# Optimization experiments

Hardware: AMD Instinct MI355X
Metric: run time of the kernel (lower is better)

## Reference

```python
import math
import jax
import jax.numpy as jnp
from jax import lax

D_MODEL = 1024
BATCH = 8
SEQ = 4096
DEPTH = 4

GRID_W = 64
CTX_LEN = 256
D_MIX = D_MODEL
D_S5 = D_MIX // 2
S5_GROUP = 16
S5_GROUPS = D_S5 // S5_GROUP
S5_STATE = 64
D_LRU = D_MIX - D_S5
LRU_HEADS = 8
LRU_HEAD_DIM = D_LRU // LRU_HEADS
CONV_W = 4
CONV_LEFT = CONV_W // 2
LRU_C = 8.0
D_IN = D_S5 + 2 * D_LRU
D_FF = -(-(8 * D_MODEL) // (3 * 256)) * 256
N_DIR = 2
EPS = 1e-6


def rms_norm(x, g):
    xf = x.astype(jnp.float32)
    var = jnp.mean(xf * xf, axis=-1, keepdims=True)
    return (xf * lax.rsqrt(var + EPS)).astype(x.dtype) * g


def adaln(cond, w, b):
    m = (jax.nn.silu(cond) @ w + b)[..., None, :]
    return jnp.split(m, 6, axis=-1)


def to_col_major(t, rows):
    b, l, ch = t.shape
    return t.reshape(b, rows, GRID_W, ch).transpose(0, 2, 1, 3).reshape(b, l, ch)


def from_col_major(t, rows):
    b, l, ch = t.shape
    return t.reshape(b, GRID_W, rows, ch).transpose(0, 2, 1, 3).reshape(b, l, ch)


def _real_combine(left, right):
    a1, b1 = left
    a2, b2 = right
    return a1 * a2, a2 * b1 + b2


def _cplx_combine(left, right):
    ar1, ai1, br1, bi1 = left
    ar2, ai2, br2, bi2 = right
    return (ar2 * ar1 - ai2 * ai1,
            ar2 * ai1 + ai2 * ar1,
            ar2 * br1 - ai2 * bi1 + br2,
            ar2 * bi1 + ai2 * br1 + bi2)


def linear_scan(a, b, h0, reverse):
    if h0 is not None:
        edge = -1 if reverse else 0
        b = b.at[:, edge].add(a[:, edge] * h0)
    _, h = lax.associative_scan(_real_combine, (a, b), axis=1, reverse=reverse)
    return h


def s5_discretise(a_re, a_im, log_dt, b_re, b_im):
    dt = jnp.exp(log_dt)[:, None]
    mag = jnp.exp(a_re * dt)
    ab_re = mag * jnp.cos(a_im * dt)
    ab_im = mag * jnp.sin(a_im * dt)
    den = a_re * a_re + a_im * a_im
    nr = ab_re - 1.0
    f_re = (nr * a_re + ab_im * a_im) / den
    f_im = (ab_im * a_re - nr * a_im) / den
    bb_re = f_re[..., None] * b_re - f_im[..., None] * b_im
    bb_im = f_re[..., None] * b_im + f_im[..., None] * b_re
    return ab_re, ab_im, bb_re, bb_im


def s5_scan(u, disc, s0, reverse):
    ab_re, ab_im, bb_re, bb_im = disc
    b, l, _ = u.shape
    ug = u.reshape(b, l, S5_GROUPS, S5_GROUP)
    x_re = jnp.einsum('blgp,gnp->blgn', ug, bb_re)
    x_im = jnp.einsum('blgp,gnp->blgn', ug, bb_im)
    if s0 is not None:
        edge = -1 if reverse else 0
        s0_re, s0_im = s0
        x_re = x_re.at[:, edge].add(ab_re * s0_re - ab_im * s0_im)
        x_im = x_im.at[:, edge].add(ab_re * s0_im + ab_im * s0_re)
    a_re = jnp.broadcast_to(ab_re, (1, l) + ab_re.shape)
    a_im = jnp.broadcast_to(ab_im, (1, l) + ab_im.shape)
    _, _, s_re, s_im = lax.associative_scan(_cplx_combine, (a_re, a_im, x_re, x_im), axis=1, reverse=reverse)
    return s_re, s_im


def s5_readout(s_re, s_im, c_re, c_im):
    y = jnp.einsum('blgn,gpn->blgp', s_re, c_re) - jnp.einsum('blgn,gpn->blgp', s_im, c_im)
    b, l = y.shape[:2]
    return y.reshape(b, l, D_S5)


def s5_glu(y, w_glu, b_glu):
    y = jax.nn.gelu(y)
    return y * jax.nn.sigmoid(y @ w_glu + b_glu)


def centred_depthwise_conv(x, w, b):
    l = x.shape[1]
    xp = jnp.pad(x, ((0, 0), (CONV_LEFT, CONV_W - 1 - CONV_LEFT), (0, 0)))
    out = xp[:, 0:l] * w[0]
    for k in range(1, CONV_W):
        out = out + xp[:, k:k + l] * w[k]
    return out + b


def block_diag(x, w, b):
    xh = x.reshape(x.shape[:-1] + (LRU_HEADS, LRU_HEAD_DIM))
    return jnp.einsum('blhi,hij->blhj', xh, w).reshape(x.shape) + b


def rglru_coeffs(x, w_rg, b_rg, w_ig, b_ig, lam):
    r = jax.nn.sigmoid(block_diag(x, w_rg, b_rg))
    i = jax.nn.sigmoid(block_diag(x, w_ig, b_ig))
    log_a = -LRU_C * r * jax.nn.softplus(-lam)
    a = jnp.exp(log_a)
    mult = jnp.sqrt(-jnp.expm1(2.0 * log_a))
    return a, mult * (i * x)


def hybrid_mixer(h_lat, h_ctx, rows, need_ctx, w_in,
                 s5_a_re, s5_a_im, s5_log_dt, s5_b_re, s5_b_im, s5_c_re, s5_c_im, s5_d, s5_w_glu, s5_b_glu,
                 lru_conv_w, lru_conv_b, lru_w_rg, lru_b_rg, lru_w_ig, lru_b_ig, lru_lambda, w_out):
    split = [D_S5, D_S5 + D_LRU]
    u_lat, xr_lat, gr_lat = jnp.split(h_lat @ w_in, split, axis=-1)
    u_ctx, xr_ctx, gr_ctx = jnp.split(h_ctx @ w_in, split, axis=-1)

    ys_lat, ys_ctx = [s5_d * u_lat], [s5_d * u_ctx]
    for d, reverse in enumerate((False, True)):
        disc = s5_discretise(s5_a_re[d], s5_a_im[d], s5_log_dt[d], s5_b_re[d], s5_b_im[d])
        edge = 0 if reverse else -1
        sc_re, sc_im = s5_scan(u_ctx, disc, None, reverse)
        sl_re, sl_im = s5_scan(u_lat, disc, (sc_re[:, edge], sc_im[:, edge]), reverse)
        ys_lat.append(s5_readout(sl_re, sl_im, s5_c_re[d], s5_c_im[d]))
        if need_ctx:
            ys_ctx.append(s5_readout(sc_re, sc_im, s5_c_re[d], s5_c_im[d]))
    y_s5_lat = s5_glu(ys_lat[0] + ys_lat[1] + ys_lat[2], s5_w_glu, s5_b_glu)

    xc_lat = centred_depthwise_conv(to_col_major(xr_lat, rows), lru_conv_w, lru_conv_b)
    xc_ctx = centred_depthwise_conv(xr_ctx, lru_conv_w, lru_conv_b)
    hs_lat, hs_ctx = [], []
    for d, reverse in enumerate((False, True)):
        edge = 0 if reverse else -1
        a_c, b_c = rglru_coeffs(xc_ctx, lru_w_rg[d], lru_b_rg[d], lru_w_ig[d], lru_b_ig[d], lru_lambda[d])
        h_c = linear_scan(a_c, b_c, None, reverse)
        a_l, b_l = rglru_coeffs(xc_lat, lru_w_rg[d], lru_b_rg[d], lru_w_ig[d], lru_b_ig[d], lru_lambda[d])
        hs_lat.append(linear_scan(a_l, b_l, h_c[:, edge], reverse))
        hs_ctx.append(h_c)
    y_lru_lat = from_col_major(hs_lat[0] + hs_lat[1], rows) * jax.nn.gelu(gr_lat)
    out_lat = jnp.concatenate([y_s5_lat, y_lru_lat], axis=-1) @ w_out

    out_ctx = None
    if need_ctx:
        y_s5_ctx = s5_glu(ys_ctx[0] + ys_ctx[1] + ys_ctx[2], s5_w_glu, s5_b_glu)
        y_lru_ctx = (hs_ctx[0] + hs_ctx[1]) * jax.nn.gelu(gr_ctx)
        out_ctx = jnp.concatenate([y_s5_ctx, y_lru_ctx], axis=-1) @ w_out
    return out_lat, out_ctx


def swiglu(h, w_ffn_in, w_ffn_out):
    gate, up = jnp.split(h @ w_ffn_in, 2, axis=-1)
    return (jax.nn.silu(gate) * up) @ w_ffn_out


def setup_inputs(seed: int = 0) -> dict:
    key = jax.random.key(seed)
    ks = jax.random.split(key, 32)
    f32 = jnp.float32

    def nrm(k, shape, scale):
        return scale * jax.random.normal(k, shape, f32)

    L, G, N, P = DEPTH, S5_GROUPS, S5_STATE, S5_GROUP
    n_idx = jnp.arange(N, dtype=f32)
    a_pow_c = jax.random.uniform(ks[24], (L, N_DIR, D_LRU), f32, 0.9, 0.999)
    a0 = a_pow_c ** (1.0 / LRU_C)
    return {
        "x": nrm(ks[0], (BATCH, SEQ, D_MODEL), 1.0),
        "c": nrm(ks[1], (BATCH, D_MODEL), 1.0),
        "ctx": nrm(ks[2], (BATCH, CTX_LEN, D_MODEL), 1.0),
        "c_ctx": nrm(ks[3], (D_MODEL,), 1.0),
        "w_ada": nrm(ks[4], (L, D_MODEL, 6 * D_MODEL), D_MODEL ** -0.5),
        "b_ada": nrm(ks[5], (L, 6 * D_MODEL), 0.02),
        "norm_gains": 1.0 + nrm(ks[6], (L, 4, D_MODEL), 0.05),
        "w_in": nrm(ks[7], (L, D_MODEL, D_IN), D_MODEL ** -0.5),
        "s5_a_re": -0.5 + nrm(ks[8], (L, N_DIR, G, N), 0.01),
        "s5_a_im": math.pi * n_idx + nrm(ks[9], (L, N_DIR, G, N), 0.01),
        "s5_log_dt": jax.random.uniform(ks[10], (L, N_DIR, G), f32, math.log(1e-3), math.log(1e-1)),
        "s5_b_re": nrm(ks[11], (L, N_DIR, G, N, P), (2 * P) ** -0.5),
        "s5_b_im": nrm(ks[12], (L, N_DIR, G, N, P), (2 * P) ** -0.5),
        "s5_c_re": nrm(ks[13], (L, N_DIR, G, P, N), (2 * N) ** -0.5),
        "s5_c_im": nrm(ks[14], (L, N_DIR, G, P, N), (2 * N) ** -0.5),
        "s5_d": nrm(ks[15], (L, D_S5), 1.0),
        "s5_w_glu": nrm(ks[16], (L, D_S5, D_S5), D_S5 ** -0.5),
        "s5_b_glu": nrm(ks[17], (L, D_S5), 0.01),
        "lru_conv_w": nrm(ks[18], (L, CONV_W, D_LRU), CONV_W ** -0.5),
        "lru_conv_b": nrm(ks[19], (L, D_LRU), 0.01),
        "lru_w_rg": nrm(ks[20], (L, N_DIR, LRU_HEADS, LRU_HEAD_DIM, LRU_HEAD_DIM), LRU_HEAD_DIM ** -0.5),
        "lru_b_rg": nrm(ks[21], (L, N_DIR, D_LRU), 0.01),
        "lru_w_ig": nrm(ks[22], (L, N_DIR, LRU_HEADS, LRU_HEAD_DIM, LRU_HEAD_DIM), LRU_HEAD_DIM ** -0.5),
        "lru_b_ig": nrm(ks[23], (L, N_DIR, D_LRU), 0.01),
        "lru_lambda": jnp.log(a0) - jnp.log1p(-a0),
        "w_out": nrm(ks[25], (L, D_MIX, D_MODEL), D_MIX ** -0.5),
        "w_ffn_in": nrm(ks[26], (L, D_MODEL, 2 * D_FF), D_MODEL ** -0.5),
        "w_ffn_out": nrm(ks[27], (L, D_FF, D_MODEL), D_FF ** -0.5),
    }


def reference(x, c, ctx, c_ctx, w_ada, b_ada, norm_gains, w_in,
              s5_a_re, s5_a_im, s5_log_dt, s5_b_re, s5_b_im, s5_c_re, s5_c_im, s5_d, s5_w_glu, s5_b_glu,
              lru_conv_w, lru_conv_b, lru_w_rg, lru_b_rg, lru_w_ig, lru_b_ig, lru_lambda,
              w_out, w_ffn_in, w_ffn_out):
    rows = x.shape[1] // GRID_W
    for layer in range(DEPTH):
        need_ctx = layer < DEPTH - 1
        g_pre_mix, g_post_mix, g_pre_ffn, g_post_ffn = norm_gains[layer]
        sh1, sc1, gt1, sh2, sc2, gt2 = adaln(c, w_ada[layer], b_ada[layer])
        csh1, csc1, cgt1, csh2, csc2, cgt2 = adaln(c_ctx, w_ada[layer], b_ada[layer])

        h_lat = rms_norm(x, g_pre_mix) * (1.0 + sc1) + sh1
        h_ctx = rms_norm(ctx, g_pre_mix) * (1.0 + csc1) + csh1
        out_lat, out_ctx = hybrid_mixer(
            h_lat, h_ctx, rows, need_ctx, w_in[layer],
            s5_a_re[layer], s5_a_im[layer], s5_log_dt[layer], s5_b_re[layer], s5_b_im[layer],
            s5_c_re[layer], s5_c_im[layer], s5_d[layer], s5_w_glu[layer], s5_b_glu[layer],
            lru_conv_w[layer], lru_conv_b[layer], lru_w_rg[layer], lru_b_rg[layer],
            lru_w_ig[layer], lru_b_ig[layer], lru_lambda[layer], w_out[layer])
        x = x + gt1 * rms_norm(out_lat, g_post_mix)

        f_lat = swiglu(rms_norm(x, g_pre_ffn) * (1.0 + sc2) + sh2, w_ffn_in[layer], w_ffn_out[layer])
        x = x + gt2 * rms_norm(f_lat, g_post_ffn)

        if need_ctx:
            ctx = ctx + cgt1 * rms_norm(out_ctx, g_post_mix)
            f_ctx = swiglu(rms_norm(ctx, g_pre_ffn) * (1.0 + csc2) + csh2, w_ffn_in[layer], w_ffn_out[layer])
            ctx = ctx + cgt2 * rms_norm(f_ctx, g_post_ffn)
    return x
```

## Files before the change

kernel.hip:

```cpp
#include <hip/hip_runtime.h>
#include <hip/hip_cooperative_groups.h>
#include <cstdio>
namespace cg = cooperative_groups;

#define LAS __attribute__((address_space(3)))
#ifndef PM
#define PM 65535
#endif
typedef unsigned short bf16_t;
typedef short bf16x8 __attribute__((ext_vector_type(8)));
typedef float f32x4 __attribute__((ext_vector_type(4)));
typedef unsigned u32x4 __attribute__((ext_vector_type(4)));
typedef float f32x2 __attribute__((ext_vector_type(2)));

constexpr int D = 1024, NB = 8, SEQ = 4096, DEPTH = 4, CTXL = 256, POS = CTXL + SEQ, MTOK = NB * POS;
constexpr int DS5 = 512, NG = 32, DLRU = 512, NH = 8, DIN = 1536, DFF = 2816;
constexpr int TS = 32, SCH = POS / TS, MS = NB * SCH, MSP = 1280, K3 = 768, K1 = 512;
constexpr int LCH = 68;
constexpr float EPS = 1e-6f;
constexpr int LDS_BYTES = 147456;

constexpr size_t WS_CTXR = 0;
constexpr size_t WS_MOD = WS_CTXR + (size_t)NB * CTXL * D * 4;
constexpr size_t WS_WL = WS_MOD + 4 * 9 * 6144 * 4;
constexpr size_t WL_IN = 0, WL_GLU = WL_IN + 3145728, WL_OUT = WL_GLU + 524288, WL_FI = WL_OUT + 2097152, WL_FO = WL_FI + 11534336, WL_LRU = WL_FO + 5767168, WL_SIZE = WL_LRU + 262144;
constexpr size_t WS_BT3 = WS_WL + 4 * WL_SIZE;
constexpr size_t WS_BT1 = WS_BT3 + 25165824;
constexpr size_t WS_AT = WS_BT1 + 8388608;
constexpr size_t WS_BIG = WS_AT + 32768;
constexpr size_t WS_US5 = WS_BIG;
constexpr size_t WS_XG = WS_US5 + 62914560;
constexpr size_t WS_HLOC = WS_XG + 71303168;
constexpr size_t WS_Y1 = WS_HLOC + 35651584;
constexpr size_t BIG_SIZE = 205520896;
constexpr size_t WS_AFF = WS_BIG;
constexpr size_t WS_R2 = WS_BIG + BIG_SIZE;
constexpr size_t WS_R3 = WS_R2 + 71303168;
constexpr size_t WS_ROWSS = WS_R3 + 71303168;
constexpr size_t WS_LAGG = WS_ROWSS + 2228224;
constexpr size_t WS_LHIN = WS_LAGG + 4456448;
constexpr size_t WS_END = WS_LHIN + 2228224;

struct Args { const float* in[28]; float* out; unsigned char* ws; };
typedef const Args __attribute__((address_space(4)))* KArgP;
__device__ __forceinline__ KArgP kargs() { KArgP p = (KArgP)__builtin_amdgcn_kernarg_segment_ptr(); asm volatile("" : "+s"(p)); return p; }
__device__ __forceinline__ int fresh_tid() { int t = threadIdx.x; asm volatile("" : "+v"(t)); return t; }
__device__ __forceinline__ int fresh_bid() { int t = blockIdx.x; asm volatile("" : "+s"(t)); return t; }
__device__ __forceinline__ unsigned char* fresh_ws() { unsigned char* w = kargs()->ws; asm volatile("" : "+s"(w)); return w; }

__device__ __forceinline__ f32x2 mk2(float x, float y) { f32x2 r; r.x = x; r.y = y; return r; }
__device__ __forceinline__ unsigned cvt_pk_bf16(float lo, float hi) { unsigned r; asm("v_cvt_pk_bf16_f32 %0, %1, %2" : "=v"(r) : "v"(lo), "v"(hi)); return r; }
__device__ __forceinline__ float bf_lo(unsigned w) { return __uint_as_float(w << 16); }
__device__ __forceinline__ float bf_hi(unsigned w) { return __uint_as_float(w & 0xffff0000u); }
__device__ __forceinline__ float sigmoidf_(float x) { return __frcp_rn(1.0f + __expf(-x)); }
__device__ __forceinline__ float gelu_tanh(float x) { const float u = 1.5957691216057308f * (x + 0.044715f * x * x * x); return x * __frcp_rn(1.0f + __expf(-u)); }
__device__ __forceinline__ float siluf_(float x) { return x * __frcp_rn(1.0f + __expf(-x)); }

constexpr int BM = 256, BK = 64, HALF = 128, HTB = HALF * BK * 2, NXCD = 8, WGM = 8;
__device__ __forceinline__ int lds_byte(int r, int c) { const int st = (r >> 4) * 2 + (c >> 5), rr = r & 15, cc = c & 31, ob = rr * 64 + cc * 2; return st * 1024 + (ob ^ (((ob >> 9) & 1) << 5)); }
__device__ __forceinline__ void stage_rc(int b, int& R, int& C) { const int st = b / 1024, sb = b % 1024, swz = sb ^ (((sb >> 9) & 1) << 5); R = (st >> 1) * 16 + swz / 64; C = (st & 1) * 32 + (swz % 64) / 2; }
__device__ __forceinline__ int perm32(int rho) { const int n = rho >> 4, i = rho & 15; return 8 * (i >> 2) + 4 * n + (i & 3); }

struct Unit { const char* A; const char* B; int pm, pn, g; };

struct PlainOrder {
    const char* A; const char* B; size_t tA, tB; int nM, nN, nwg, G, c;
    __device__ void init(const void* A_, int lda, const void* B_, int ldb, int M, int N, int G_, int c_) {
        A = (const char*)A_; B = (const char*)B_; tA = (size_t)BM * lda * 2; tB = (size_t)BM * ldb * 2; nM = M / BM; nN = N / BM; nwg = nM * nN; G = G_; c = c_; }
    __device__ __forceinline__ bool next(int i, Unit& u) const {
        const long L = (long)i * G + c; if (L >= nwg) return false;
        int wgid = (int)L; { const int q = nwg / NXCD, r = nwg % NXCD, xcd = wgid % NXCD, off = wgid / NXCD; wgid = (xcd < r ? xcd * (q + 1) : r * (q + 1) + (xcd - r) * q) + off; }
        const int nig = WGM * nN, gid = wgid / nig, fm = gid * WGM, gsz = (nM - fm) < WGM ? (nM - fm) : WGM;
        u.pm = fm + ((wgid % nig) % gsz); u.pn = (wgid % nig) / gsz; u.g = 0;
        u.A = A + (size_t)u.pm * tA; u.B = B + (size_t)u.pn * tB; return true;
    }
};
struct BatchOrder {
    const char* A; const char* B; size_t tA, tB, gA, gB; int nM, nN, total, G, c;
    __device__ void init(const void* A_, int lda, size_t gA_, const void* B_, int ldb, size_t gB_, int nM_, int nN_, int ng, int G_, int c_) {
        A = (const char*)A_; B = (const char*)B_; tA = (size_t)BM * lda * 2; tB = (size_t)BM * ldb * 2; gA = gA_; gB = gB_; nM = nM_; nN = nN_; total = nM_ * nN_ * ng; G = G_; c = c_; }
    __device__ __forceinline__ bool next(int i, Unit& u) const {
        const long L = (long)i * G + c; if (L >= total) return false;
        const int per = nM * nN, g = (int)L / per, r = (int)L % per; u.g = g; u.pn = r / nM; u.pm = r % nM;
        u.A = A + (size_t)g * gA + (size_t)u.pm * tA; u.B = B + (size_t)g * gB + (size_t)u.pn * tB; return true;
    }
};

template <class Epi, class Sched>
__device__ __forceinline__ void gemm_phase(LAS unsigned char* lds, const int lda, const int ldb, const int K, const Sched& S, const Epi& E) {
    int tid_ = threadIdx.x; asm volatile("" : "+v"(tid_));
    const int tid = tid_, wid = __builtin_amdgcn_readfirstlane(tid >> 6), lane = tid & 63, wr = wid >> 2, wc = wid & 3, fr = lane & 15, fq = lane >> 4;
    const int nt = K / BK;
    unsigned voffA[2], voffB[2];
#pragma unroll
    for (int i = 0; i < 2; ++i) { int R, C; stage_rc(tid * 16 + i * 8192, R, C); const int Rb = Epi::PERM ? ((R & ~31) + perm32(R & 31)) : R;
        voffA[i] = (unsigned)(R * lda + C) * 2u; voffB[i] = (unsigned)(Rb * ldb + C) * 2u; }
    const size_t kstep = (size_t)(BK * 2);
    const size_t hstepA = (size_t)HALF * lda * 2, hstepB = (size_t)HALF * ldb * 2;
    const unsigned ldsw = (unsigned)wid * 1024u;
    const int aoff = lds_byte(wr * 64 + fr, fq * 8), boff = lds_byte(wc * 32 + fr, fq * 8);
#define PG8_SA(b, h) (((b) * 2 + (h)) * HTB)
#define PG8_SB(b, h) ((4 + (b) * 2 + (h)) * HTB)
#define PG8_STAGE(bufoff, gbase, voff) do { _Pragma("unroll") for (int _i = 0; _i < 2; ++_i) \
        __builtin_amdgcn_global_load_lds((const unsigned*)((const char*)(gbase) + (voff)[_i]), (LAS unsigned*)(lds + (bufoff) + ldsw + _i * 8192), 16, 0, 0); } while (0)
#define PG8_LDA(dst, b, h) do { _Pragma("unroll") for (int m = 0; m < 4; ++m) _Pragma("unroll") for (int k = 0; k < 2; ++k) dst[m][k] = *(const LAS bf16x8*)(lds + PG8_SA(b, h) + aoff + m * 2048 + k * 1024); } while (0)
#define PG8_LDB(dst, b, h) do { _Pragma("unroll") for (int n = 0; n < 2; ++n) _Pragma("unroll") for (int k = 0; k < 2; ++k) dst[n][k] = *(const LAS bf16x8*)(lds + PG8_SB(b, h) + boff + n * 2048 + k * 1024); } while (0)
#define PG8_MMA(ai, bj, At, Bt) do { __builtin_amdgcn_s_setprio(1); _Pragma("unroll") for (int m = 0; m < 4; ++m) _Pragma("unroll") for (int n = 0; n < 2; ++n) _Pragma("unroll") for (int k = 0; k < 2; ++k) \
        acc[ai][bj][m][n] = __builtin_amdgcn_mfma_f32_16x16x32_bf16(Bt[n][k], At[m][k], acc[ai][bj][m][n], 0, 0, 0); __builtin_amdgcn_s_setprio(0); } while (0)
#define PG8_WAIT_V(n) asm volatile("s_waitcnt vmcnt(" #n ")" ::: "memory")
#define PG8_WAIT_L(n) asm volatile("s_waitcnt lgkmcnt(" #n ")" ::: "memory")
#define PG8_BAR __builtin_amdgcn_s_barrier()
#define PG8_SCHED __builtin_amdgcn_sched_barrier(0)
    Unit cur, nxt; int ui = 0;
    if (!S.next(0, cur)) return;
    f32x4 acc[2][2][4][2];
#pragma unroll
    for (int a = 0; a < 2; ++a)
#pragma unroll
        for (int b = 0; b < 2; ++b)
#pragma unroll
            for (int m = 0; m < 4; ++m)
#pragma unroll
                for (int n = 0; n < 2; ++n) acc[a][b][m][n] = (f32x4){0.f, 0.f, 0.f, 0.f};
    bf16x8 At[4][2], B0[2][2], B1[2][2];
    const char* cA = cur.A; const char* cB = cur.B;
    PG8_STAGE(PG8_SB(0, 0), cB, voffB); PG8_STAGE(PG8_SA(0, 0), cA, voffA); PG8_STAGE(PG8_SB(0, 1), cB + hstepB, voffB); PG8_STAGE(PG8_SA(0, 1), cA + hstepA, voffA);
    if (wr == 1) PG8_BAR;
    PG8_WAIT_V(4); PG8_BAR;
    PG8_STAGE(PG8_SB(1, 0), cB + kstep, voffB); PG8_STAGE(PG8_SA(1, 0), cA + kstep, voffA); PG8_STAGE(PG8_SB(1, 1), cB + hstepB + kstep, voffB);
    PG8_WAIT_V(6); PG8_BAR;
    for (;;) {
        const bool has_next = S.next(ui + 1, nxt);
        const char* nA = has_next ? nxt.A : cA; const char* nB = has_next ? nxt.B : cB;
        for (int t = 0; t < nt; t += 2) {
            const bool last = (t == nt - 2);
            const char* a1 = cA + (size_t)(t + 1) * kstep;
            const char* a2 = last ? nA : cA + (size_t)(t + 2) * kstep; const char* b2 = last ? nB : cB + (size_t)(t + 2) * kstep;
            const char* a3 = a2 + kstep; const char* b3 = b2 + kstep;
            PG8_LDB(B0, 0, 0); PG8_SCHED; PG8_LDA(At, 0, 0); PG8_STAGE(PG8_SA(1, 1), a1 + hstepA, voffA);
            PG8_WAIT_L(8); PG8_BAR; PG8_WAIT_L(0); PG8_MMA(0, 0, At, B0); PG8_BAR; PG8_SCHED;
            PG8_LDB(B1, 0, 1); PG8_STAGE(PG8_SB(0, 0), b2, voffB);
            PG8_BAR; PG8_WAIT_L(0); PG8_MMA(0, 1, At, B1); PG8_BAR;
            PG8_LDA(At, 0, 1); PG8_STAGE(PG8_SA(0, 0), a2, voffA);
            PG8_BAR; PG8_WAIT_L(0); PG8_MMA(1, 0, At, B0); PG8_BAR; PG8_SCHED;
            PG8_STAGE(PG8_SB(0, 1), b2 + hstepB, voffB);
            PG8_WAIT_V(6); PG8_BAR; PG8_MMA(1, 1, At, B1); PG8_BAR;
            PG8_LDB(B0, 1, 0); PG8_SCHED; PG8_LDA(At, 1, 0); PG8_STAGE(PG8_SA(0, 1), a2 + hstepA, voffA);
            PG8_WAIT_L(8); PG8_BAR; PG8_WAIT_L(0); PG8_MMA(0, 0, At, B0); PG8_BAR; PG8_SCHED;
            PG8_LDB(B1, 1, 1); PG8_STAGE(PG8_SB(1, 0), b3, voffB);
            PG8_BAR; PG8_WAIT_L(0); PG8_MMA(0, 1, At, B1); PG8_BAR;
            PG8_LDA(At, 1, 1); PG8_STAGE(PG8_SA(1, 0), a3, voffA);
            PG8_BAR; PG8_WAIT_L(0); PG8_MMA(1, 0, At, B0); PG8_BAR; PG8_SCHED;
            PG8_STAGE(PG8_SB(1, 1), b3 + hstepB, voffB);
            PG8_WAIT_V(6); PG8_BAR; PG8_MMA(1, 1, At, B1); PG8_BAR;
        }
        E(acc, cur, wr, wc, fr, fq);
        if (!has_next) break;
#pragma unroll
        for (int a = 0; a < 2; ++a)
#pragma unroll
            for (int b = 0; b < 2; ++b)
#pragma unroll
                for (int m = 0; m < 4; ++m)
#pragma unroll
                    for (int n = 0; n < 2; ++n) acc[a][b][m][n] = (f32x4){0.f, 0.f, 0.f, 0.f};
        cur = nxt; cA = nA; cB = nB; ++ui;
    }
    PG8_WAIT_V(0);
    if (wr == 0) PG8_BAR;
    PG8_BAR;
#undef PG8_SA
#undef PG8_SB
#undef PG8_STAGE
#undef PG8_LDA
#undef PG8_LDB
#undef PG8_MMA
#undef PG8_WAIT_V
#undef PG8_WAIT_L
#undef PG8_BAR
#undef PG8_SCHED
}

typedef f32x4 AccT[2][2][4][2];

struct EpiIn {
    static constexpr bool PERM = true;
    bf16_t* us5; bf16_t* xg;
    __device__ __forceinline__ void operator()(const AccT& acc, const Unit& u, int wr, int wc, int fr, int fq) const {
#pragma unroll
        for (int ai = 0; ai < 2; ++ai)
#pragma unroll
            for (int m = 0; m < 4; ++m) {
                const int row = u.pm * BM + ai * HALF + wr * 64 + m * 16 + fr;
#pragma unroll
// ... 315 lines not shown
            u32x4 w; w.x = cvt_pk_bf16(hv[0], hv[1]); w.y = cvt_pk_bf16(hv[2], hv[3]); w.z = cvt_pk_bf16(hv[4], hv[5]); w.w = cvt_pk_bf16(hv[6], hv[7]);
            *(u32x4*)(h + c0) = w; }
    }
}

__device__ __forceinline__ int lru_tok(int b, int cl, int j) {
    if (cl < 4) { const int p = cl * 64 + j; return (p >= 0 && p < CTXL) ? b * POS + p : -1; }
    const int jj = (cl - 4) * 64 + j; if (jj < 0 || jj >= SEQ) return -1;
    return b * POS + CTXL + (jj & 63) * 64 + (jj >> 6);
}
template <int MODE>
__device__ void lru_unit(KArgP a, unsigned char* ws, LAS unsigned char* lds, int layer, int b, int cl, int head) {
    const int tid = fresh_tid(), lane = tid & 63, wv = tid >> 6;
    LAS float* xr_s = (LAS float*)lds;
    LAS float* xcf = (LAS float*)(lds + 17408);
    LAS bf16_t* xcb = (LAS bf16_t*)(lds + 33792);
    LAS f32x2* ab = (LAS f32x2*)(lds + 43008);
    LAS f32x2* sagg = (LAS f32x2*)(lds + 108544);
    const bf16_t* xg = (const bf16_t*)(ws + WS_XG);
    for (int idx = tid; idx < 67 * 8; idx += 512) {
        const int pi = idx >> 3, c8 = (idx & 7) * 8, tok = lru_tok(b, cl, pi - 2);
        u32x4 v = (u32x4){0u, 0u, 0u, 0u};
        if (tok >= 0) v = *(const u32x4*)(xg + (size_t)tok * 1024 + head * 64 + c8);
        LAS float* dp = xr_s + pi * 64 + c8;
        dp[0] = bf_lo(v.x); dp[1] = bf_hi(v.x); dp[2] = bf_lo(v.y); dp[3] = bf_hi(v.y); dp[4] = bf_lo(v.z); dp[5] = bf_hi(v.z); dp[6] = bf_lo(v.w); dp[7] = bf_hi(v.w);
    }
    __syncthreads();
    {
        const int t = tid >> 3, c8 = (tid & 7) * 8;
        const float* cw = a->in[18] + (size_t)layer * 4 * 512 + head * 64 + c8;
        const float* cbias = a->in[19] + layer * 512 + head * 64 + c8;
#pragma unroll
        for (int e = 0; e < 8; ++e) {
            float v = cbias[e];
#pragma unroll
            for (int k = 0; k < 4; ++k) v += cw[k * 512 + e] * xr_s[(t + k) * 64 + c8 + e];
            xcf[t * 64 + c8 + e] = v;
            xcb[t * 72 + c8 + e] = (bf16_t)(cvt_pk_bf16(v, 0.f) & 0xffffu);
        }
    }
    __syncthreads();
    {
        const int d = wv >> 2, cb = wv & 3, fr = lane & 15, fq = lane >> 4;
        const bf16_t* Wl = (const bf16_t*)(ws + WS_WL + (size_t)layer * WL_SIZE + WL_LRU) + (size_t)head * 256 * 64;
        bf16x8 Bf[2][2], Af[4][2];
#pragma unroll
        for (int gt = 0; gt < 2; ++gt)
#pragma unroll
            for (int ks = 0; ks < 2; ++ks) Bf[gt][ks] = *(const bf16x8*)(Wl + (size_t)((d * 2 + gt) * 64 + cb * 16 + fr) * 64 + ks * 32 + fq * 8);
#pragma unroll
        for (int m = 0; m < 4; ++m)
#pragma unroll
            for (int ks = 0; ks < 2; ++ks) Af[m][ks] = *(const LAS bf16x8*)(xcb + (16 * m + fr) * 72 + ks * 32 + fq * 8);
        f32x4 acc[2][4];
#pragma unroll
        for (int gt = 0; gt < 2; ++gt)
#pragma unroll
            for (int m = 0; m < 4; ++m) { acc[gt][m] = (f32x4){0.f, 0.f, 0.f, 0.f};
#pragma unroll
                for (int ks = 0; ks < 2; ++ks) acc[gt][m] = __builtin_amdgcn_mfma_f32_16x16x32_bf16(Af[m][ks], Bf[gt][ks], acc[gt][m], 0, 0, 0); }
        const int ch = cb * 16 + fr, hc = head * 64 + ch, pidx = (layer * 2 + d) * 512 + hc;
        const float brg = a->in[21][pidx], big = a->in[23][pidx], lam = a->in[24][pidx];
        const float ex = __expf(-lam);
        const float sp = ex < 0.1f ? ex * (1.f - ex * (0.5f - ex * (0.33333333f - ex * 0.25f))) : __logf(1.f + ex);
#pragma unroll
        for (int m = 0; m < 4; ++m)
#pragma unroll
            for (int rg = 0; rg < 4; ++rg) {
                const int t = 16 * m + 4 * fq + rg;
                const float r = sigmoidf_(acc[0][m][rg] + brg), ig = sigmoidf_(acc[1][m][rg] + big);
                const float la = -8.0f * r * sp, av = __expf(la), z = 2.f * la;
                const float om = z > -0.3f ? -z * (1.f + 0.5f * z * (1.f + 0.33333333f * z * (1.f + 0.25f * z * (1.f + 0.2f * z * (1.f + 0.16666667f * z))))) : 1.f - __expf(z);
                const float bv = sqrtf(om) * ig * xcf[t * 64 + ch];
                ab[(d * 64 + t) * 64 + ch] = mk2(av, bv);
            }
    }
    __syncthreads();
    const int seg = tid >> 7, d2 = (tid >> 6) & 1, ch2 = tid & 63;
    {
        float A = 1.f, H = 0.f;
#pragma unroll
        for (int q = 0; q < 16; ++q) { const int t = seg * 16 + (d2 ? 15 - q : q); const f32x2 v = ab[(d2 * 64 + t) * 64 + ch2]; H = v.x * H + v.y; A *= v.x; }
        sagg[(seg * 2 + d2) * 64 + ch2] = mk2(A, H);
    }
    __syncthreads();
    const size_t gidx = ((size_t)(b * LCH + cl) * 2 + d2) * 512 + head * 64 + ch2;
    if (MODE == 0) {
        if (seg == 0) {
            float A = 1.f, H = 0.f;
#pragma unroll
            for (int s = 0; s < 4; ++s) { const f32x2 v = sagg[((d2 ? 3 - s : s) * 2 + d2) * 64 + ch2]; H = v.x * H + v.y; A *= v.x; }
            ((f32x2*)(ws + WS_LAGG))[gidx] = mk2(A, H);
        }
    } else {
        float H = ((const float*)(ws + WS_LHIN))[gidx];
        if (d2 == 0) { for (int s = 0; s < seg; ++s) { const f32x2 v = sagg[(s * 2) * 64 + ch2]; H = v.x * H + v.y; } }
        else { for (int s = 3; s > seg; --s) { const f32x2 v = sagg[(s * 2 + 1) * 64 + ch2]; H = v.x * H + v.y; } }
#pragma unroll
        for (int q = 0; q < 16; ++q) { const int t = seg * 16 + (d2 ? 15 - q : q); const f32x2 v = ab[(d2 * 64 + t) * 64 + ch2]; H = v.x * H + v.y; ab[(d2 * 64 + t) * 64 + ch2].y = H; }
        __syncthreads();
        const int t = tid >> 3, c8 = (tid & 7) * 8, tok = lru_tok(b, cl, t);
        const u32x4 gv = *(const u32x4*)(xg + (size_t)tok * 1024 + 512 + head * 64 + c8);
        const float gr[8] = {bf_lo(gv.x), bf_hi(gv.x), bf_lo(gv.y), bf_hi(gv.y), bf_lo(gv.z), bf_hi(gv.z), bf_lo(gv.w), bf_hi(gv.w)};
        float o[8];
#pragma unroll
        for (int e = 0; e < 8; ++e) o[e] = (ab[t * 64 + c8 + e].y + ab[(64 + t) * 64 + c8 + e].y) * gelu_tanh(gr[e]);
        u32x4 w; w.x = cvt_pk_bf16(o[0], o[1]); w.y = cvt_pk_bf16(o[2], o[3]); w.z = cvt_pk_bf16(o[4], o[5]); w.w = cvt_pk_bf16(o[6], o[7]);
        *(u32x4*)((bf16_t*)(ws + WS_R2) + (size_t)tok * 1024 + 512 + head * 64 + c8) = w;
    }
    __syncthreads();
}
template <int MODE>
__device__ void phase_lru(KArgP a, unsigned char* ws, LAS unsigned char* lds, int layer) {
    for (int U = (int)(gridDim.x - 1 - fresh_bid()); U < NB * LCH * NH; U += gridDim.x) {
        const int head = U & 7, bc = U >> 3; lru_unit<MODE>(a, ws, lds, layer, bc / LCH, bc % LCH, head);
    }
}

__device__ void phase_carry(unsigned char* ws) {
    const int tid = fresh_tid(), bid = fresh_bid();
    const int lane = tid & 63, wid = tid >> 6;
    for (int item = wid * gridDim.x + bid; item < 640; item += 8 * gridDim.x) {
        if (item < 512) {
            const int g = item >> 4, b = (item >> 1) & 7, d = item & 1, n = lane;
            const f32x2 aT = ((const f32x2*)(ws + WS_AT))[(g * 2 + d) * 64 + n];
            const f32x2* hl = (const f32x2*)(ws + WS_HLOC) + ((size_t)(g * MS + b * SCH) * 256 + d * 128 + 2 * n) / 2;
            unsigned* hin = (unsigned*)(ws + WS_US5) + ((size_t)(g * MSP + b * SCH) * K3 + 512 + d * 128 + 2 * n) / 2;
            float hr = 0.f, hi = 0.f;
            for (int ib = 0; ib < SCH / 8; ++ib) {
                f32x2 L[8];
#pragma unroll
                for (int e = 0; e < 8; ++e) { const int i = ib * 8 + e, c = d == 0 ? i : (i < 8 ? 7 - i : 143 - i); L[e] = hl[(size_t)c * 128]; }
#pragma unroll
                for (int e = 0; e < 8; ++e) { const int i = ib * 8 + e, c = d == 0 ? i : (i < 8 ? 7 - i : 143 - i);
                    hin[(size_t)c * (K3 / 2)] = cvt_pk_bf16(hr, hi);
                    const float nr = aT.x * hr - aT.y * hi + L[e].x, ni = aT.x * hi + aT.y * hr + L[e].y; hr = nr; hi = ni; }
            }
        } else {
            const int tl = (item - 512) * 64 + lane, b = tl >> 10, d = (tl >> 9) & 1, ch = tl & 511;
            const f32x2* ag = (const f32x2*)(ws + WS_LAGG) + ((size_t)b * LCH * 2 + d) * 512 + ch;
            float* hin = (float*)(ws + WS_LHIN) + ((size_t)b * LCH * 2 + d) * 512 + ch;
            float H = 0.f;
            for (int ib = 0; ib < LCH / 4; ++ib) {
                f32x2 L[4];
#pragma unroll
                for (int e = 0; e < 4; ++e) { const int i = ib * 4 + e, cl = d == 0 ? i : (i < 4 ? 3 - i : 71 - i); L[e] = ag[(size_t)cl * 1024]; }
#pragma unroll
                for (int e = 0; e < 4; ++e) { const int i = ib * 4 + e, cl = d == 0 ? i : (i < 4 ? 3 - i : 71 - i); hin[(size_t)cl * 1024] = H; H = L[e].x * H + L[e].y; }
            }
        }
    }
}

__global__ void __launch_bounds__(512, 2) mega(Args a_unused) {
    extern __shared__ __attribute__((aligned(16))) unsigned char lds_raw[];
    LAS unsigned char* lds = (LAS unsigned char*)lds_raw;
    cg::grid_group grid = cg::this_grid();
    const int G = gridDim.x, c = blockIdx.x;
#define PH_BEGIN KArgP a = kargs(); unsigned char* ws = fresh_ws(); (void)a; (void)ws;

#if PM & 1
    { PH_BEGIN for (int g = c; g < NG; g += G) s5tab_group(a, ws, lds, 0, g); }
#endif
#if PM & 2
    { PH_BEGIN phase_mod(a, ws, lds); }
#endif
#if PM & 4
    { PH_BEGIN phase_wconv(a, ws, lds); }
#endif
    grid.sync();
#if PM & 8
    { PH_BEGIN phase_norm<0>(a, ws, 0); }
#endif
    grid.sync();

#pragma unroll 1
    for (int l = 0; l < DEPTH; ++l) {
#if PM & 16
        { PH_BEGIN unsigned char* wl = ws + WS_WL + (size_t)l * WL_SIZE;
          PlainOrder S; S.init(ws + WS_R2, 1024, wl + WL_IN, 1024, MTOK, DIN, G, c); EpiIn E{(bf16_t*)(ws + WS_US5), (bf16_t*)(ws + WS_XG)};
          gemm_phase<EpiIn, PlainOrder>(lds, 1024, 1024, 1024, S, E); }
#endif
        grid.sync();
#if PM & 32
        { PH_BEGIN BatchOrder S; S.init(ws + WS_US5, K3, (size_t)MSP * K3 * 2, ws + WS_BT1, K1, (size_t)256 * K1 * 2, MSP / BM, 1, NG, G, c); EpiHloc E{(float*)(ws + WS_HLOC)};
          gemm_phase<EpiHloc, BatchOrder>(lds, K3, K1, K1, S, E); }
#endif
#if PM & 2048
        { PH_BEGIN phase_lru<0>(a, ws, lds, l); }
#endif
        grid.sync();
#if PM & 8192
        { PH_BEGIN phase_carry(ws); }
#endif
        grid.sync();
#if PM & 64
        { PH_BEGIN BatchOrder S; S.init(ws + WS_US5, K3, (size_t)MSP * K3 * 2, ws + WS_BT3, K3, (size_t)512 * K3 * 2, MSP / BM, 2, NG, G, c); EpiY1 E{(bf16_t*)(ws + WS_Y1)};
          gemm_phase<EpiY1, BatchOrder>(lds, K3, K3, K3, S, E); }
#endif
#if PM & 4096
        { PH_BEGIN phase_lru<1>(a, ws, lds, l); }
#endif
        grid.sync();
#if PM & 128
        { PH_BEGIN unsigned char* wl = ws + WS_WL + (size_t)l * WL_SIZE;
          PlainOrder S; S.init(ws + WS_Y1, 512, wl + WL_GLU, 512, MTOK, 512, G, c); EpiGlu E{(const bf16_t*)(ws + WS_Y1), (bf16_t*)(ws + WS_R2), a->in[17] + l * 512};
          gemm_phase<EpiGlu, PlainOrder>(lds, 512, 512, 512, S, E); }
#endif
        grid.sync();
#if PM & 256
        { PH_BEGIN unsigned char* wl = ws + WS_WL + (size_t)l * WL_SIZE;
          PlainOrder S; S.init(ws + WS_R2, 1024, wl + WL_OUT, 1024, MTOK, 1024, G, c); EpiOut E{(bf16_t*)(ws + WS_R3), (float*)(ws + WS_ROWSS)};
          gemm_phase<EpiOut, PlainOrder>(lds, 1024, 1024, 1024, S, E); }
#endif
        grid.sync();
#if PM & 1
        { PH_BEGIN if (l + 1 < DEPTH) for (int g = c; g < NG; g += G) s5tab_group(a, ws, lds, l + 1, g); }
#endif
#if PM & 16384
        { PH_BEGIN phase_norm<1>(a, ws, l); }
#endif
        grid.sync();
#if PM & 512
        { PH_BEGIN unsigned char* wl = ws + WS_WL + (size_t)l * WL_SIZE;
          PlainOrder S; S.init(ws + WS_R2, 1024, wl + WL_FI, 1024, MTOK, 2 * DFF, G, c); EpiFfn E{(bf16_t*)(ws + WS_AFF)};
          gemm_phase<EpiFfn, PlainOrder>(lds, 1024, 1024, 1024, S, E); }
#endif
        grid.sync();
#if PM & 1024
        { PH_BEGIN unsigned char* wl = ws + WS_WL + (size_t)l * WL_SIZE;
          PlainOrder S; S.init(ws + WS_AFF, DFF, wl + WL_FO, DFF, MTOK, 1024, G, c); EpiOut E{(bf16_t*)(ws + WS_R3), (float*)(ws + WS_ROWSS)};
          gemm_phase<EpiOut, PlainOrder>(lds, DFF, DFF, DFF, S, E); }
#endif
        grid.sync();
#if PM & 32768
        { PH_BEGIN phase_norm<2>(a, ws, l); }
#endif
        if (l + 1 < DEPTH) grid.sync();
    }
}

extern "C" void kernel_launch(void* const* d_in, const int* in_sizes, int n_in, void* d_out, int out_size, void* d_ws, size_t ws_size, hipStream_t stream) {
    static int grid = 0;
    if (grid == 0) {
        if (n_in != 28 || out_size != NB * SEQ * D || ws_size < WS_END) { fprintf(stderr, "kernel_launch: unexpected shapes (n_in %d, out %d, ws %zu, need %zu)\n", n_in, out_size, ws_size, (size_t)WS_END); grid = -1; return; }
        int dev = 0, cus = 0, per_cu = 0;
        hipGetDevice(&dev); hipDeviceGetAttribute(&cus, hipDeviceAttributeMultiprocessorCount, dev);
        if (hipFuncSetAttribute((const void*)mega, hipFuncAttributeMaxDynamicSharedMemorySize, LDS_BYTES) != hipSuccess) { fprintf(stderr, "kernel_launch: hipFuncSetAttribute failed\n"); grid = -1; return; }
        if (hipOccupancyMaxActiveBlocksPerMultiprocessor(&per_cu, (const void*)mega, 512, LDS_BYTES) != hipSuccess || per_cu < 1) { fprintf(stderr, "kernel_launch: occupancy query says %d\n", per_cu); per_cu = 1; }
        (void)hipGetLastError();
        grid = cus * 1;
        if (grid <= 0) grid = 256;
    }
    if (grid < 0) return;
    Args a{};
    for (int i = 0; i < 28; ++i) a.in[i] = (const float*)d_in[i];
    a.out = (float*)d_out; a.ws = (unsigned char*)d_ws;
    void* args[] = {&a};
    hipError_t e = hipLaunchCooperativeKernel((const void*)mega, dim3(grid), dim3(512), args, LDS_BYTES, stream);
    if (e != hipSuccess) fprintf(stderr, "kernel_launch: cooperative launch failed: %s (grid %d)\n", hipGetErrorString(e), grid);
}
```

Measured before the change: 7.680 ms.

## Replace cooperative grid syncs with hierarchical per-XCD atomic barrier

Swaps most cg grid.sync calls for a custom two-level barrier. Blocks first arrive on a per-XCD counter, then one leader per XCD arrives on a top-level counter, and waiters spin with s_sleep plus a timeout escape. Barrier counters live in a new workspace region that is zeroed by a memset before each launch. It also adds REP_* macros (default 1) that repeat phases for timing experiments. The aim is to cut grid-wide barrier latency across the many phase boundaries per layer, at the cost of a hand-written memory-ordering protocol and an extra memset launch.

Measured after the change: 6.884 ms. 10.4% less time.

```diff
diff --git a/kernel.hip b/kernel.hip
--- a/kernel.hip
+++ b/kernel.hip
@@ -6,6 +6,18 @@
 #define LAS __attribute__((address_space(3)))
 #ifndef PM
 #define PM 65535
+#endif
+#ifndef REP_LRU
+#define REP_LRU 1
+#endif
+#ifndef REP_P0
+#define REP_P0 1
+#endif
+#ifndef REP_CARRY
+#define REP_CARRY 1
+#endif
+#ifndef REP_GEMM
+#define REP_GEMM 1
 #endif
 typedef unsigned short bf16_t;
 typedef short bf16x8 __attribute__((ext_vector_type(8)));
@@ -39,7 +51,8 @@
 constexpr size_t WS_ROWSS = WS_R3 + 71303168;
 constexpr size_t WS_LAGG = WS_ROWSS + 2228224;
 constexpr size_t WS_LHIN = WS_LAGG + 4456448;
-constexpr size_t WS_END = WS_LHIN + 2228224;
+constexpr size_t WS_BAR = WS_LHIN + 2228224;
+constexpr size_t WS_END = WS_BAR + 16384;
 
 struct Args { const float* in[28]; float* out; unsigned char* ws; };
 typedef const Args __attribute__((address_space(4)))* KArgP;
@@ -661,14 +674,75 @@
     }
 }
 
+#define XB_TMO      128
+#define XB_XCNT(j)  (256  + 64 * (j))
+#define XB_XSUB(j)  (1280 + 64 * (j))
+#define XB_XGEN(j)  (2304 + 64 * (j))
+#define XB_TOP      3328
+#define XB_TOPGEN   3392
+#define XCD_BAR_WORDS 3456
+#define XB_SPIN_CAP (1u << 22)
+__device__ __forceinline__ unsigned xb_ld(unsigned* p)              { return __hip_atomic_load(p, __ATOMIC_RELAXED, __HIP_MEMORY_SCOPE_AGENT); }
+__device__ __forceinline__ unsigned xb_add(unsigned* p, unsigned v) { return __hip_atomic_fetch_add(p, v, __ATOMIC_RELAXED, __HIP_MEMORY_SCOPE_AGENT); }
+__device__ __forceinline__ unsigned xb_xcc_id() { return (unsigned)__builtin_amdgcn_s_getreg((3 << 11) | 20) & 0xFu; }
+#define XB_SPIN(cond, bar) do { unsigned _sp = 0; while (cond) { __builtin_amdgcn_s_sleep(1); \
+    if ((++_sp & 255u) == 0u) { if (xb_ld(&(bar)[XB_TMO])) break; if (_sp > XB_SPIN_CAP) { atomicAdd(&(bar)[XB_TMO], 1u); break; } } } } while (0)
+__device__ __forceinline__ void xcd_barrier_complete(unsigned* bar, unsigned x, unsigned& nloc, unsigned& nx) {
+    const unsigned G = gridDim.x * gridDim.y * gridDim.z;
+    unsigned sum, cnt, mine, sp = 0u;
+    for (;;) {
+        sum = 0u; cnt = 0u; mine = 0u;
+#pragma unroll
+        for (unsigned j = 0; j < 16; ++j) { const unsigned c = xb_ld(&bar[XB_XCNT(j)]); sum += c; cnt += (c > 0u) ? 1u : 0u; mine = (j == x) ? c : mine; }
+        if (sum == G) break;
+        __builtin_amdgcn_s_sleep(1);
+        if ((++sp & 255u) == 0u) { if (xb_ld(&bar[XB_TMO])) break; if (sp > XB_SPIN_CAP) { atomicAdd(&bar[XB_TMO], 1u); break; } }
+    }
+    nloc = mine > 0u ? mine : 1u; nx = cnt > 0u ? cnt : 1u;
+}
+__device__ __forceinline__ void xcd_barrier(unsigned* bar, volatile LAS unsigned* st) {
+    asm volatile("s_waitcnt vmcnt(0)" ::: "memory");
+    __syncthreads();
+    if (threadIdx.x == 0) {
+        const unsigned x = xb_xcc_id();
+        __builtin_amdgcn_s_waitcnt(0);
+        unsigned nloc = st[0], nx = st[1];
+        if (nloc == 0u) { xcd_barrier_complete(bar, x, nloc, nx); st[0] = nloc; st[1] = nx; }
+        const unsigned old = xb_add(&bar[XB_XSUB(x)], 1u);
+        const unsigned gen = old / nloc;
+        if (old + 1u == (gen + 1u) * nloc) {
+            __builtin_amdgcn_fence(__ATOMIC_RELEASE, "agent");
+            asm volatile("s_waitcnt vmcnt(0)" ::: "memory");
+            const unsigned og = xb_add(&bar[XB_TOP], 1u);
+            const unsigned tg = og / nx;
+            if (og + 1u == (tg + 1u) * nx) xb_add(&bar[XB_TOPGEN], 1u);
+            else XB_SPIN(xb_ld(&bar[XB_TOPGEN]) == tg, bar);
+            __builtin_amdgcn_fence(__ATOMIC_ACQUIRE, "agent");
+            xb_add(&bar[XB_XGEN(x)], 1u);
+            asm volatile("s_waitcnt vmcnt(0)" ::: "memory");
+        } else {
+            XB_SPIN(xb_ld(&bar[XB_XGEN(x)]) == gen, bar);
+            __builtin_amdgcn_fence(__ATOMIC_ACQUIRE, "agent");
+            asm volatile("s_waitcnt vmcnt(0)" ::: "memory");
+        }
+    }
+    __syncthreads();
+}
+
 __global__ void __launch_bounds__(512, 2) mega(Args a_unused) {
     extern __shared__ __attribute__((aligned(16))) unsigned char lds_raw[];
     LAS unsigned char* lds = (LAS unsigned char*)lds_raw;
     cg::grid_group grid = cg::this_grid();
     const int G = gridDim.x, c = blockIdx.x;
+    volatile LAS unsigned* bst = (volatile LAS unsigned*)(lds + (LDS_BYTES - 16));
+    unsigned* const gbar = (unsigned*)(kargs()->ws + WS_BAR);
+    if (threadIdx.x == 0) { bst[0] = 0u; bst[1] = 0u; (void)xb_add(&gbar[XB_XCNT(xb_xcc_id())], 1u); }
+    __syncthreads();
+#define GSYNC() xcd_barrier(gbar, bst)
 #define PH_BEGIN KArgP a = kargs(); unsigned char* ws = fresh_ws(); (void)a; (void)ws;
 
 #if PM & 1
+    for (int rep = 0; rep < REP_P0; ++rep) {
     { PH_BEGIN for (int g = c; g < NG; g += G) s5tab_group(a, ws, lds, 0, g); }
 #endif
 #if PM & 2
@@ -677,75 +751,76 @@
 #if PM & 4
     { PH_BEGIN phase_wconv(a, ws, lds); }
 #endif
+    }
     grid.sync();
 #if PM & 8
     { PH_BEGIN phase_norm<0>(a, ws, 0); }
 #endif
-    grid.sync();
+    GSYNC();
 
 #pragma unroll 1
     for (int l = 0; l < DEPTH; ++l) {
 #if PM & 16
-        { PH_BEGIN unsigned char* wl = ws + WS_WL + (size_t)l * WL_SIZE;
+        for (int rep = 0; rep < REP_GEMM; ++rep) { PH_BEGIN unsigned char* wl = ws + WS_WL + (size_t)l * WL_SIZE;
           PlainOrder S; S.init(ws + WS_R2, 1024, wl + WL_IN, 1024, MTOK, DIN, G, c); EpiIn E{(bf16_t*)(ws + WS_US5), (bf16_t*)(ws + WS_XG)};
           gemm_phase<EpiIn, PlainOrder>(lds, 1024, 1024, 1024, S, E); }
 #endif
-        grid.sync();
+        GSYNC();
 #if PM & 32
-        { PH_BEGIN BatchOrder S; S.init(ws + WS_US5, K3, (size_t)MSP * K3 * 2, ws + WS_BT1, K1, (size_t)256 * K1 * 2, MSP / BM, 1, NG, G, c); EpiHloc E{(float*)(ws + WS_HLOC)};
+        for (int rep = 0; rep < REP_GEMM; ++rep) { PH_BEGIN BatchOrder S; S.init(ws + WS_US5, K3, (size_t)MSP * K3 * 2, ws + WS_BT1, K1, (size_t)256 * K1 * 2, MSP / BM, 1, NG, G, c); EpiHloc E{(float*)(ws + WS_HLOC)};
           gemm_phase<EpiHloc, BatchOrder>(lds, K3, K1, K1, S, E); }
 #endif
 #if PM & 2048
-        { PH_BEGIN phase_lru<0>(a, ws, lds, l); }
-#endif
-        grid.sync();
+        for (int rep = 0; rep < REP_LRU; ++rep) { PH_BEGIN phase_lru<0>(a, ws, lds, l); }
+#endif
+        GSYNC();
 #if PM & 8192
-        { PH_BEGIN phase_carry(ws); }
-#endif
-        grid.sync();
+        for (int rep = 0; rep < REP_CARRY; ++rep) { PH_BEGIN phase_carry(ws); }
+#endif
+        GSYNC();
 #if PM & 64
-        { PH_BEGIN BatchOrder S; S.init(ws + WS_US5, K3, (size_t)MSP * K3 * 2, ws + WS_BT3, K3, (size_t)512 * K3 * 2, MSP / BM, 2, NG, G, c); EpiY1 E{(bf16_t*)(ws + WS_Y1)};
+        for (int rep = 0; rep < REP_GEMM; ++rep) { PH_BEGIN BatchOrder S; S.init(ws + WS_US5, K3, (size_t)MSP * K3 * 2, ws + WS_BT3, K3, (size_t)512 * K3 * 2, MSP / BM, 2, NG, G, c); EpiY1 E{(bf16_t*)(ws + WS_Y1)};
           gemm_phase<EpiY1, BatchOrder>(lds, K3, K3, K3, S, E); }
 #endif
 #if PM & 4096
-        { PH_BEGIN phase_lru<1>(a, ws, lds, l); }
-#endif
-        grid.sync();
+        for (int rep = 0; rep < REP_LRU; ++rep) { PH_BEGIN phase_lru<1>(a, ws, lds, l); }
+#endif
+        GSYNC();
 #if PM & 128
-        { PH_BEGIN unsigned char* wl = ws + WS_WL + (size_t)l * WL_SIZE;
+        for (int rep = 0; rep < REP_GEMM; ++rep) { PH_BEGIN unsigned char* wl = ws + WS_WL + (size_t)l * WL_SIZE;
           PlainOrder S; S.init(ws + WS_Y1, 512, wl + WL_GLU, 512, MTOK, 512, G, c); EpiGlu E{(const bf16_t*)(ws + WS_Y1), (bf16_t*)(ws + WS_R2), a->in[17] + l * 512};
           gemm_phase<EpiGlu, PlainOrder>(lds, 512, 512, 512, S, E); }
 #endif
-        grid.sync();
+        GSYNC();
 #if PM & 256
-        { PH_BEGIN unsigned char* wl = ws + WS_WL + (size_t)l * WL_SIZE;
+        for (int rep = 0; rep < REP_GEMM; ++rep) { PH_BEGIN unsigned char* wl = ws + WS_WL + (size_t)l * WL_SIZE;
           PlainOrder S; S.init(ws + WS_R2, 1024, wl + WL_OUT, 1024, MTOK, 1024, G, c); EpiOut E{(bf16_t*)(ws + WS_R3), (float*)(ws + WS_ROWSS)};
           gemm_phase<EpiOut, PlainOrder>(lds, 1024, 1024, 1024, S, E); }
 #endif
-        grid.sync();
+        GSYNC();
 #if PM & 1
         { PH_BEGIN if (l + 1 < DEPTH) for (int g = c; g < NG; g += G) s5tab_group(a, ws, lds, l + 1, g); }
 #endif
 #if PM & 16384
         { PH_BEGIN phase_norm<1>(a, ws, l); }
 #endif
-        grid.sync();
+        GSYNC();
 #if PM & 512
-        { PH_BEGIN unsigned char* wl = ws + WS_WL + (size_t)l * WL_SIZE;
+        for (int rep = 0; rep < REP_GEMM; ++rep) { PH_BEGIN unsigned char* wl = ws + WS_WL + (size_t)l * WL_SIZE;
           PlainOrder S; S.init(ws + WS_R2, 1024, wl + WL_FI, 1024, MTOK, 2 * DFF, G, c); EpiFfn E{(bf16_t*)(ws + WS_AFF)};
           gemm_phase<EpiFfn, PlainOrder>(lds, 1024, 1024, 1024, S, E); }
 #endif
-        grid.sync();
+        GSYNC();
 #if PM & 1024
-        { PH_BEGIN unsigned char* wl = ws + WS_WL + (size_t)l * WL_SIZE;
+        for (int rep = 0; rep < REP_GEMM; ++rep) { PH_BEGIN unsigned char* wl = ws + WS_WL + (size_t)l * WL_SIZE;
           PlainOrder S; S.init(ws + WS_AFF, DFF, wl + WL_FO, DFF, MTOK, 1024, G, c); EpiOut E{(bf16_t*)(ws + WS_R3), (float*)(ws + WS_ROWSS)};
           gemm_phase<EpiOut, PlainOrder>(lds, DFF, DFF, DFF, S, E); }
 #endif
-        grid.sync();
+        GSYNC();
 #if PM & 32768
         { PH_BEGIN phase_norm<2>(a, ws, l); }
 #endif
-        if (l + 1 < DEPTH) grid.sync();
+        if (l + 1 < DEPTH) GSYNC();
     }
 }
 
@@ -762,6 +837,7 @@
         if (grid <= 0) grid = 256;
     }
     if (grid < 0) return;
+    if (hipMemsetAsync((char*)d_ws + WS_BAR, 0, 16384, stream) != hipSuccess) { fprintf(stderr, "kernel_launch: memset failed\n"); return; }
     Args a{};
     for (int i = 0; i < 28; ++i) a.in[i] = (const float*)d_in[i];
     a.out = (float*)d_out; a.ws = (unsigned char*)d_ws;
```
